# Performance work log

Hardware: AMD Instinct MI355X
Metric: run time of the kernel (lower is better)

The kernel has to match this reference:

```python
"""Two-layer hybrid streaming-encoder trunk, YOCO-style dual path.

Layer 0 (self-decoder half): adaLN-modulated pre-RMSNorm -> chunked attention with a
learned, clipped relative-position bias over a band of the own chunk plus 8 previous
chunks -> residual; adaLN-modulated pre-RMSNorm -> gated MLP with a causal depthwise
convolution (width 3) between up-projection and activation -> residual.
After the last A layer (including its channel mixer) one shared MLA key/value set
(compressed latent -> per-head nope keys and values, plus one decoupled rotary key)
is built from the residual stream.
Layer 1 (cross-decoder half): adaLN-modulated pre-RMSNorm -> multi-head latent
attention (own low-rank query path) against the shared K/V with a block-causal chunk
mask -> residual; conv gated MLP -> residual. Final RMSNorm.

Inputs: x (BATCH, SEQ, D_MODEL) f32, c (BATCH, D_MODEL) f32, positions (BATCH, SEQ) int32,
plus parameters. Output: (BATCH, SEQ, D_MODEL).
"""
import jax, jax.numpy as jnp
from jax import lax

D_MODEL = 1024
BATCH = 2
SEQ = 8192
DEPTH = 2

CHUNK = 64
N_A_LAYERS = max(1, DEPTH // 2)
N_B_LAYERS = DEPTH - N_A_LAYERS
A_HEADS = 16
A_HEAD_DIM = D_MODEL // A_HEADS
A_LEFT_CHUNKS = 8
A_BAND = (A_LEFT_CHUNKS + 1) * CHUNK
A_MAX_REL = 2 * CHUNK
B_HEADS = 16
B_NOPE_DIM = 64
B_ROPE_DIM = 32
B_V_DIM = 64
B_Q_LORA = 384
B_KV_LORA = 256
ROPE_THETA = 10000.0
Q_BLOCK = 128
FFN_DIM = 2816
CONV_WIDTH = 3
NORM_EPS = 1e-6
NEG_INF = -1e30


def rms_norm(x, g):
    xf = x.astype(jnp.float32)
    y = xf * lax.rsqrt(jnp.mean(xf * xf, axis=-1, keepdims=True) + NORM_EPS)
    return (y * g.astype(jnp.float32)).astype(x.dtype)


def modulate(x, shift, scale):
    return x * (1.0 + scale[:, None, :]) + shift[:, None, :]


def rope_tables(positions):
    half = B_ROPE_DIM // 2
    inv_freq = jnp.power(jnp.float32(ROPE_THETA),
                         -jnp.arange(half, dtype=jnp.float32) * (2.0 / B_ROPE_DIM))
    ang = positions.astype(jnp.float32)[..., None] * inv_freq
    return jnp.cos(ang), jnp.sin(ang)


def apply_rope(t, cos, sin):
    half = t.shape[-1] // 2
    tf = t.astype(jnp.float32)
    t1, t2 = tf[..., :half], tf[..., half:]
    return jnp.concatenate([t1 * cos - t2 * sin, t2 * cos + t1 * sin], axis=-1).astype(t.dtype)


def chunk_rel_attention(hn, wqkv, wo, rel_bias):
    B, S, _ = hn.shape
    nc = S // CHUNK
    qkv = (hn @ wqkv).reshape(B, S, 3, A_HEADS, A_HEAD_DIM)
    q, k, v = qkv[:, :, 0], qkv[:, :, 1], qkv[:, :, 2]
    pad = A_LEFT_CHUNKS * CHUNK
    kp = jnp.pad(k, ((0, 0), (pad, 0), (0, 0), (0, 0)))
    vp = jnp.pad(v, ((0, 0), (pad, 0), (0, 0), (0, 0)))
    qi = jnp.arange(CHUNK)[:, None]
    kj = jnp.arange(A_BAND)[None, :]
    rel = jnp.clip(qi + pad - kj, -A_MAX_REL, A_MAX_REL) + A_MAX_REL
    bias = rel_bias.astype(jnp.float32)[:, rel]
    scale = A_HEAD_DIM ** -0.5
    band_idx = jnp.arange(A_BAND)

    def one_chunk(n):
        start = n * CHUNK
        qc = lax.dynamic_slice_in_dim(q, start, CHUNK, axis=1)
        kc = lax.dynamic_slice_in_dim(kp, start, A_BAND, axis=1)
        vc = lax.dynamic_slice_in_dim(vp, start, A_BAND, axis=1)
        s = jnp.einsum('bqhd,bkhd->bhqk', qc, kc).astype(jnp.float32) * scale + bias[None]
        valid = (start - pad + band_idx) >= 0
        s = jnp.where(valid[None, None, None, :], s, NEG_INF)
        p = jax.nn.softmax(s, axis=-1).astype(vc.dtype)
        return jnp.einsum('bhqk,bkhd->bqhd', p, vc)

    o = lax.map(one_chunk, jnp.arange(nc))
    o = jnp.moveaxis(o, 0, 1).reshape(B, S, A_HEADS * A_HEAD_DIM)
    return o @ wo


def shared_kv(h, c_act, kv_mod_w, kv_mod_b, kv_norm_g, wdkv, kv_lat_norm_g, wuk, wuv, wkr, cos, sin):
    B, S, _ = h.shape
    shift, scale = jnp.split(c_act @ kv_mod_w + kv_mod_b, 2, axis=-1)
    hn = modulate(rms_norm(h, kv_norm_g), shift, scale)
    ckv = rms_norm(hn @ wdkv, kv_lat_norm_g)
    k_nope = (ckv @ wuk).reshape(B, S, B_HEADS, B_NOPE_DIM)
    v = (ckv @ wuv).reshape(B, S, B_HEADS, B_V_DIM)
    k_rope = apply_rope(hn @ wkr, cos, sin)
    return k_nope, k_rope, v


def mla_attention(hn, wdq, q_norm_g, wuq, wqr, wo, k_nope, k_rope, v, cos, sin):
    B, S, _ = hn.shape
    cq = rms_norm(hn @ wdq, q_norm_g)
    q_nope = (cq @ wuq).reshape(B, S, B_HEADS, B_NOPE_DIM)
    q_rope = apply_rope((cq @ wqr).reshape(B, S, B_HEADS, B_ROPE_DIM),
                        cos[:, :, None, :], sin[:, :, None, :])
    key_chunk = jnp.arange(S) // CHUNK
    scale = (B_NOPE_DIM + B_ROPE_DIM) ** -0.5

    def one_block(i):
        start = i * Q_BLOCK
        qn = lax.dynamic_slice_in_dim(q_nope, start, Q_BLOCK, axis=1)
        qr = lax.dynamic_slice_in_dim(q_rope, start, Q_BLOCK, axis=1)
        s = (jnp.einsum('bqhd,bkhd->bhqk', qn, k_nope).astype(jnp.float32)
             + jnp.einsum('bqhd,bkd->bhqk', qr, k_rope).astype(jnp.float32)) * scale
        q_chunk = (start + jnp.arange(Q_BLOCK)) // CHUNK
        mask = key_chunk[None, :] <= q_chunk[:, None]
        s = jnp.where(mask[None, None], s, NEG_INF)
        p = jax.nn.softmax(s, axis=-1).astype(v.dtype)
        return jnp.einsum('bhqk,bkhd->bqhd', p, v)

    o = lax.map(one_block, jnp.arange(S // Q_BLOCK))
    o = jnp.moveaxis(o, 0, 1).reshape(B, S, B_HEADS * B_V_DIM)
    return o @ wo


def conv_ffn(hn, win, conv_w, conv_b, wout):
    S = hn.shape[1]
    u = hn @ win
    up = jnp.pad(u, ((0, 0), (CONV_WIDTH - 1, 0), (0, 0)))
    y = conv_b
    for tap in range(CONV_WIDTH):
        y = y + up[:, tap:tap + S] * conv_w[tap]
    gate, val = jnp.split(y, 2, axis=-1)
    return (jax.nn.silu(gate) * val) @ wout


def setup_inputs(seed: int = 0) -> dict:
    key = jax.random.key(seed)
    ks = iter(jax.random.split(key, 40))
    D = D_MODEL

    def nrm(shape, scale):
        return jax.random.normal(next(ks), shape, jnp.float32) * scale

    def gain(shape):
        return 1.0 + nrm(shape, 0.02)

    x = nrm((BATCH, SEQ, D), 1.0)
    c = nrm((BATCH, D), 1.0)
    positions = (jnp.arange(SEQ, dtype=jnp.int32)[None, :]
                 + jax.random.randint(next(ks), (BATCH, 1), 0, 4096, dtype=jnp.int32))
    return {
        "x": x,
        "c": c,
        "positions": positions,
        "mod_w": nrm((DEPTH, D, 6 * D), 0.5 * D ** -0.5),
        "mod_b": nrm((DEPTH, 6 * D), 0.02),
        "norm1_g": gain((DEPTH, D)),
        "norm2_g": gain((DEPTH, D)),
        "a_wqkv": nrm((N_A_LAYERS, D, 3 * A_HEADS * A_HEAD_DIM), D ** -0.5),
        "a_wo": nrm((N_A_LAYERS, A_HEADS * A_HEAD_DIM, D), (A_HEADS * A_HEAD_DIM) ** -0.5),
        "a_rel_bias": nrm((N_A_LAYERS, A_HEADS, 2 * A_MAX_REL + 1), 0.5),
        "kv_mod_w": nrm((D, 2 * D), 0.5 * D ** -0.5),
        "kv_mod_b": nrm((2 * D,), 0.02),
        "kv_norm_g": gain((D,)),
        "b_wdkv": nrm((D, B_KV_LORA), D ** -0.5),
        "b_kv_lat_norm_g": gain((B_KV_LORA,)),
        "b_wuk": nrm((B_KV_LORA, B_HEADS * B_NOPE_DIM), B_KV_LORA ** -0.5),
        "b_wuv": nrm((B_KV_LORA, B_HEADS * B_V_DIM), B_KV_LORA ** -0.5),
        "b_wkr": nrm((D, B_ROPE_DIM), D ** -0.5),
        "b_wdq": nrm((N_B_LAYERS, D, B_Q_LORA), D ** -0.5),
        "b_q_norm_g": gain((N_B_LAYERS, B_Q_LORA)),
        "b_wuq": nrm((N_B_LAYERS, B_Q_LORA, B_HEADS * B_NOPE_DIM), B_Q_LORA ** -0.5),
        "b_wqr": nrm((N_B_LAYERS, B_Q_LORA, B_HEADS * B_ROPE_DIM), B_Q_LORA ** -0.5),
        "b_wo": nrm((N_B_LAYERS, B_HEADS * B_V_DIM, D), (B_HEADS * B_V_DIM) ** -0.5),
        "f_win": nrm((DEPTH, D, 2 * FFN_DIM), D ** -0.5),
        "f_conv_w": nrm((DEPTH, CONV_WIDTH, 2 * FFN_DIM), CONV_WIDTH ** -0.5),
        "f_conv_b": nrm((DEPTH, 2 * FFN_DIM), 0.02),
        "f_wout": nrm((DEPTH, FFN_DIM, D), FFN_DIM ** -0.5),
        "final_g": gain((D,)),
    }


def reference(x, c, positions, mod_w, mod_b, norm1_g, norm2_g, a_wqkv, a_wo, a_rel_bias,
              kv_mod_w, kv_mod_b, kv_norm_g, b_wdkv, b_kv_lat_norm_g, b_wuk, b_wuv, b_wkr,
              b_wdq, b_q_norm_g, b_wuq, b_wqr, b_wo, f_win, f_conv_w, f_conv_b, f_wout, final_g):
    c_act = jax.nn.silu(c)
    cos, sin = rope_tables(positions)
    h = x
    kv = None
    for l in range(DEPTH):
        mod = c_act @ mod_w[l] + mod_b[l]
        sh1, sc1, g1, sh2, sc2, g2 = jnp.split(mod, 6, axis=-1)
        hn = modulate(rms_norm(h, norm1_g[l]), sh1, sc1)
        if l < N_A_LAYERS:
            mix = chunk_rel_attention(hn, a_wqkv[l], a_wo[l], a_rel_bias[l])
        else:
            j = l - N_A_LAYERS
            mix = mla_attention(hn, b_wdq[j], b_q_norm_g[j], b_wuq[j], b_wqr[j], b_wo[j],
                                kv[0], kv[1], kv[2], cos, sin)
        h = h + g1[:, None, :] * mix
        hn = modulate(rms_norm(h, norm2_g[l]), sh2, sc2)
        h = h + g2[:, None, :] * conv_ffn(hn, f_win[l], f_conv_w[l], f_conv_b[l], f_wout[l])
        if l == N_A_LAYERS - 1:
            kv = shared_kv(h, c_act, kv_mod_w, kv_mod_b, kv_norm_g, b_wdkv, b_kv_lat_norm_g,
                           b_wuk, b_wuv, b_wkr, cos, sin)
    return rms_norm(h, final_g)
```

## Files before the change

### kernel.hip

```cpp
#include <hip/hip_runtime.h>
#include <hip/hip_cooperative_groups.h>
#include <cstdio>
#include <cstdint>
#ifndef REP_MLA
#define REP_MLA 1
#endif
#ifndef REP_ATTA
#define REP_ATTA 1
#endif
#ifndef REP_FFNIN
#define REP_FFNIN 1
#endif
#ifndef REP_QKV
#define REP_QKV 1
#endif
#ifndef REP_P0
#define REP_P0 1
#endif
#ifndef EXTRA_SYNCS
#define EXTRA_SYNCS 0
#endif
#ifndef REP_NORM1
#define REP_NORM1 1
#endif
// ... 228 lines not shown
        const int row0 = u.pm * BM + wr * 64 + fr, cl = wc * 32 + 4 * fq;
        const bool second = u.pn >= 4; const int ct = (second ? u.pn - 4 : u.pn) * 256; bf16_t* O = second ? O1 : O0; constexpr int ld = DM;
#pragma unroll
        for (int ai = 0; ai < 2; ++ai)
#pragma unroll
            for (int m = 0; m < 4; ++m) { const int row = row0 + ai * HALF + m * 16; float rs;
                if (ISQ) { const f32x4 a = *(const f32x4*)(ssq + (size_t)row * 8), b2 = *(const f32x4*)(ssq + (size_t)row * 8 + 4);
                    rs = __builtin_amdgcn_rsqf((((a[0] + a[1]) + (a[2] + a[3])) + ((b2[0] + b2[1]) + (b2[2] + b2[3]))) * (1.0f / QL) + EPS) * QS_B; }
                else { const f32x4 a = *(const f32x4*)(ssq + (size_t)row * 4); rs = __builtin_amdgcn_rsqf(((a[0] + a[1]) + (a[2] + a[3])) * (1.0f / KVL) + EPS); }
                asm volatile("" : "+v"(rs) :: "memory");
                if (ISQ && second) {
                    const f32x4 c = *(const f32x4*)(cosT + (size_t)row * 16 + 4 * fq), s = *(const f32x4*)(sinT + (size_t)row * 16 + 4 * fq);
#pragma unroll
                    for (int bj = 0; bj < 2; ++bj) { const f32x4 t1 = acc[ai][bj][m][0] * rs, t2 = acc[ai][bj][m][1] * rs;
                        const f32x4 o1 = t1 * c - t2 * s, o2 = t2 * c + t1 * s;
                        u32x2 w1, w2; w1.x = cvt_pk_bf16(o1[0], o1[1]); w1.y = cvt_pk_bf16(o1[2], o1[3]); w2.x = cvt_pk_bf16(o2[0], o2[1]); w2.y = cvt_pk_bf16(o2[2], o2[3]);
                        bf16_t* p = O + (size_t)row * ld + ct + bj * HALF + cl; *(u32x2*)p = w1; *(u32x2*)(p + 16) = w2; asm volatile("" ::: "memory"); }
                } else {
#pragma unroll
                    for (int bj = 0; bj < 2; ++bj)
#pragma unroll
                        for (int n = 0; n < 2; ++n) { const f32x4 v = acc[ai][bj][m][n] * rs; u32x2 w; w.x = cvt_pk_bf16(v[0], v[1]); w.y = cvt_pk_bf16(v[2], v[3]);
                            *(u32x2*)(O + (size_t)row * ld + ct + bj * HALF + cl + n * 16) = w; }
                }
                asm volatile("" ::: "memory"); }
    }
};
template <class Epi, class Sched, bool ALIGN_EPI = false, bool SP2 = false>
__device__ __forceinline__ void gemm_phase(PG8_LAS unsigned char* lds, const int K, const Sched& S, const Epi& E) {
    int tid_ = threadIdx.x; asm volatile("" : "+v"(tid_));
    const int tid = tid_, wid = __builtin_amdgcn_readfirstlane(tid >> 6), lane = tid & 63, wr = wid >> 2, wc = wid & 3, fr = lane & 15, fq = lane >> 4;
    const int nt = K / BK;
    unsigned voffA[2], voffB[2];
#pragma unroll
    for (int i = 0; i < 2; ++i) { int R, C; stage_rc(tid * 16 + i * 8192, R, C); const int Rb = Epi::PERM ? ((R & ~31) + perm32(R & 31)) : R;
        voffA[i] = (unsigned)(R * K + C) * 2u; voffB[i] = (unsigned)(Rb * K + C) * 2u; }
    const size_t kstep = (size_t)(BK * 2);
    const size_t hstep = (size_t)HALF * K * 2;
    const unsigned ldsw = (unsigned)wid * 1024u;
    const int aoff = lds_byte(wr * 64 + fr, fq * 8), boff = lds_byte(wc * 32 + fr, fq * 8);
#define PG8_SA(b, h) (((b) * 2 + (h)) * HTB)
#define PG8_SB(b, h) ((4 + (b) * 2 + (h)) * HTB)
#define PG8_STAGE(bufoff, gbase, voff) do { _Pragma("unroll") for (int _i = 0; _i < 2; ++_i) \
        __builtin_amdgcn_global_load_lds((const unsigned*)((const char*)(gbase) + (voff)[_i]), (PG8_LAS unsigned*)(lds + (bufoff) + ldsw + _i * 8192), 16, 0, 0); } while (0)
#define PG8_LDA(dst, b, h) do { _Pragma("unroll") for (int m = 0; m < 4; ++m) _Pragma("unroll") for (int k = 0; k < 2; ++k) dst[m][k] = *(const PG8_LAS bf16x8*)(lds + PG8_SA(b, h) + aoff + m * 2048 + k * 1024); } while (0)
#define PG8_LDB(dst, b, h) do { _Pragma("unroll") for (int n = 0; n < 2; ++n) _Pragma("unroll") for (int k = 0; k < 2; ++k) dst[n][k] = *(const PG8_LAS bf16x8*)(lds + PG8_SB(b, h) + boff + n * 2048 + k * 1024); } while (0)
#define PG8_MMA(ai, bj, At, Bt) do { __builtin_amdgcn_s_setprio(1); _Pragma("unroll") for (int m = 0; m < 4; ++m) _Pragma("unroll") for (int n = 0; n < 2; ++n) _Pragma("unroll") for (int k = 0; k < 2; ++k) \
        acc[ai][bj][m][n] = __builtin_amdgcn_mfma_f32_16x16x32_bf16(Bt[n][k], At[m][k], acc[ai][bj][m][n], 0, 0, 0); __builtin_amdgcn_s_setprio(0); } while (0)
#define PG8_WAIT_V(n) asm volatile("s_waitcnt vmcnt(" #n ")" ::: "memory")
#define PG8_WAIT_L(n) asm volatile("s_waitcnt lgkmcnt(" #n ")" ::: "memory")
#define PG8_BAR __builtin_amdgcn_s_barrier()
#define PG8_SCHED __builtin_amdgcn_sched_barrier(0)
    Unit cur, nxt; int ui = 0;
    if (!S.next(0, cur)) return;
    f32x4 acc[2][2][4][2];
#pragma unroll
    for (int a = 0; a < 2; ++a)
#pragma unroll
        for (int b = 0; b < 2; ++b)
#pragma unroll
            for (int m = 0; m < 4; ++m)
#pragma unroll
                for (int n = 0; n < 2; ++n) acc[a][b][m][n] = (f32x4){0.f, 0.f, 0.f, 0.f};
    bf16x8 At[4][2], B0[2][2], B1[2][2];
    const char* cA = S.abase(cur); const char* cB = S.bbase(cur);
    if constexpr (SP2) {
        PG8_STAGE(PG8_SB(0, 0), cB, voffB); PG8_STAGE(PG8_SB(0, 1), cB + hstep, voffB); PG8_STAGE(PG8_SA(0, 0), cA, voffA); PG8_STAGE(PG8_SA(0, 1), cA + hstep, voffA);
        if (wr == 1) PG8_BAR;
        PG8_WAIT_V(2); PG8_BAR;
        PG8_STAGE(PG8_SB(1, 0), cB + kstep, voffB); PG8_STAGE(PG8_SA(1, 0), cA + kstep, voffA); PG8_STAGE(PG8_SB(1, 1), cB + hstep + kstep, voffB);
        PG8_WAIT_V(6); PG8_BAR;
    } else {
        PG8_STAGE(PG8_SB(0, 0), cB, voffB); PG8_STAGE(PG8_SA(0, 0), cA, voffA); PG8_STAGE(PG8_SB(0, 1), cB + hstep, voffB); PG8_STAGE(PG8_SA(0, 1), cA + hstep, voffA);
        if (wr == 1) PG8_BAR;
        PG8_WAIT_V(4); PG8_BAR;
        PG8_STAGE(PG8_SB(1, 0), cB + kstep, voffB); PG8_STAGE(PG8_SA(1, 0), cA + kstep, voffA); PG8_STAGE(PG8_SB(1, 1), cB + hstep + kstep, voffB);
        PG8_WAIT_V(6); PG8_BAR;
    }
    for (;;) {
        const bool has_next = S.next(ui + 1, nxt);
        const char* nA = has_next ? S.abase(nxt) : cA; const char* nB = has_next ? S.bbase(nxt) : cB;
        for (int t = 0; t < nt; t += 2) {
            const bool last = (t == nt - 2);
            const char* a1 = cA + (size_t)(t + 1) * kstep;
            const char* a2 = last ? nA : cA + (size_t)(t + 2) * kstep; const char* b2 = last ? nB : cB + (size_t)(t + 2) * kstep;
            const char* a3 = a2 + kstep; const char* b3 = b2 + kstep;
            if constexpr (SP2) {
            PG8_LDB(B0, 0, 0); PG8_LDB(B1, 0, 1); PG8_SCHED; PG8_LDA(At, 0, 0); PG8_STAGE(PG8_SA(1, 1), a1 + hstep, voffA);
            PG8_WAIT_V(8); PG8_WAIT_L(0); PG8_BAR; PG8_MMA(0, 0, At, B0); PG8_MMA(0, 1, At, B1); PG8_BAR; PG8_SCHED;
            PG8_LDA(At, 0, 1); PG8_STAGE(PG8_SB(0, 0), b2, voffB); PG8_STAGE(PG8_SB(0, 1), b2 + hstep, voffB); PG8_STAGE(PG8_SA(0, 0), a2, voffA);
            PG8_WAIT_V(8); PG8_WAIT_L(0); PG8_BAR; PG8_MMA(1, 0, At, B0); PG8_MMA(1, 1, At, B1); PG8_BAR; PG8_SCHED;
            PG8_LDB(B0, 1, 0); PG8_LDB(B1, 1, 1); PG8_SCHED; PG8_LDA(At, 1, 0); PG8_STAGE(PG8_SA(0, 1), a2 + hstep, voffA);
            PG8_WAIT_V(8); PG8_WAIT_L(0); PG8_BAR; PG8_MMA(0, 0, At, B0); PG8_MMA(0, 1, At, B1); PG8_BAR; PG8_SCHED;
            PG8_LDA(At, 1, 1); PG8_STAGE(PG8_SB(1, 0), b3, voffB); PG8_STAGE(PG8_SB(1, 1), b3 + hstep, voffB); PG8_STAGE(PG8_SA(1, 0), a3, voffA);
            PG8_WAIT_V(8); PG8_WAIT_L(0); PG8_BAR; PG8_MMA(1, 0, At, B0); PG8_MMA(1, 1, At, B1); PG8_BAR; PG8_SCHED;
            } else {
            PG8_LDB(B0, 0, 0); PG8_SCHED; PG8_LDA(At, 0, 0); PG8_STAGE(PG8_SA(1, 1), a1 + hstep, voffA);
            PG8_WAIT_L(8); PG8_BAR; PG8_WAIT_L(0); PG8_MMA(0, 0, At, B0); PG8_BAR; PG8_SCHED;
            PG8_LDB(B1, 0, 1); PG8_STAGE(PG8_SB(0, 0), b2, voffB);
            PG8_BAR; PG8_WAIT_L(0); PG8_MMA(0, 1, At, B1); PG8_BAR;
            PG8_LDA(At, 0, 1); PG8_STAGE(PG8_SA(0, 0), a2, voffA);
            PG8_BAR; PG8_WAIT_L(0); PG8_MMA(1, 0, At, B0); PG8_BAR; PG8_SCHED;
            PG8_STAGE(PG8_SB(0, 1), b2 + hstep, voffB);
            PG8_WAIT_V(6); PG8_BAR; PG8_MMA(1, 1, At, B1); PG8_BAR;
            PG8_LDB(B0, 1, 0); PG8_SCHED; PG8_LDA(At, 1, 0); PG8_STAGE(PG8_SA(0, 1), a2 + hstep, voffA);
            PG8_WAIT_L(8); PG8_BAR; PG8_WAIT_L(0); PG8_MMA(0, 0, At, B0); PG8_BAR; PG8_SCHED;
            PG8_LDB(B1, 1, 1); PG8_STAGE(PG8_SB(1, 0), b3, voffB);
            PG8_BAR; PG8_WAIT_L(0); PG8_MMA(0, 1, At, B1); PG8_BAR;
            PG8_LDA(At, 1, 1); PG8_STAGE(PG8_SA(1, 0), a3, voffA);
            PG8_BAR; PG8_WAIT_L(0); PG8_MMA(1, 0, At, B0); PG8_BAR; PG8_SCHED;
            PG8_STAGE(PG8_SB(1, 1), b3 + hstep, voffB);
            PG8_WAIT_V(6); PG8_BAR; PG8_MMA(1, 1, At, B1); PG8_BAR;
            }
        }
        if constexpr (ALIGN_EPI) { if (wr == 0) PG8_BAR; }
        E(acc, cur, wr, wc, fr, fq, lds);
        if (!has_next) break;
#pragma unroll
        for (int a = 0; a < 2; ++a)
#pragma unroll
            for (int b = 0; b < 2; ++b)
#pragma unroll
                for (int m = 0; m < 4; ++m)
#pragma unroll
                    for (int n = 0; n < 2; ++n) acc[a][b][m][n] = (f32x4){0.f, 0.f, 0.f, 0.f};
        cur = nxt; cA = nA; cB = nB; ++ui;
        if constexpr (ALIGN_EPI) { if (wr == 1) PG8_BAR; }
    }
    PG8_WAIT_V(0);
    if constexpr (!ALIGN_EPI) { if (wr == 0) PG8_BAR; }
    PG8_BAR;
#undef PG8_SA
#undef PG8_SB
#undef PG8_STAGE
#undef PG8_LDA
#undef PG8_LDB
#undef PG8_MMA
#undef PG8_WAIT_V
#undef PG8_WAIT_L
#undef PG8_BAR
#undef PG8_SCHED
}
}
namespace att {
__device__ __forceinline__ int crow(int r, int hi) { return (r & 3) + 8 * (r >> 2) + 4 * hi; }
typedef short v4i16_t __attribute__((ext_vector_type(4)));
__device__ __forceinline__ s16x4 vtr(const LAS unsigned char* p) { return __builtin_bit_cast(s16x4, __builtin_amdgcn_ds_read_tr16_b64_v4i16((LAS v4i16_t*)p)); }
#define MFMA32(a, b, c) __builtin_amdgcn_mfma_f32_32x32x16_bf16((a), (b), (c), 0, 0, 0)

template <int DQK, bool BIAS, int NB>
__device__ __forceinline__ void attn_unit(LAS unsigned char* lds, int b, int h, int q0, const bf16_t* Qn, const bf16_t* Qr, const bf16_t* Kn, const bf16_t* Kr,
                                          const bf16_t* Vg, bf16_t* Og, const float* biasg) {
    constexpr int NC = DQK / 8, KSZ = NC * 1024, ND = DQK / 16;
    constexpr int OFF_V = 2 * KSZ, OFF_WSF = OFF_V + 3 * 8192, OFF_BT = OFF_WSF + 8 * 64 * NB * 4;
    int tid_ = threadIdx.x; asm volatile("" : "+v"(tid_));
    const int tid = tid_, lane = tid & 63, r32 = lane & 31, hi = lane >> 5; const int wid = __builtin_amdgcn_readfirstlane(tid >> 6);
    const bool grpA = wid < 4;
    const size_t rowbase = (size_t)b * SEQ;
    const int qw = q0 + wid * 32 * NB;
    const int cwv = qw >> 6, c0 = q0 >> 6;
    const int tlo = BIAS ? (c0 - 8 > 0 ? c0 - 8 : 0) : 0, thi = c0 + 4 * NB;
    const int wlo = BIAS ? (cwv - 8 > 0 ? cwv - 8 : 0) : 0, whi = cwv;
    LAS float* wsf = (LAS float*)(lds + OFF_WSF) + wid * 64 * NB;
    LAS float* bt = (LAS float*)(lds + OFF_BT);
    bf16x8 qf[NB][ND];
#pragma unroll
    for (int nb = 0; nb < NB; ++nb) {
        const size_t qrow = rowbase + qw + nb * 32 + r32;
#pragma unroll
        for (int d0 = 0; d0 < 4; ++d0) qf[nb][d0] = *(const bf16x8*)(Qn + qrow * DM + h * 64 + d0 * 16 + hi * 8);
        if constexpr (DQK == 96) {
#pragma unroll
            for (int d0 = 4; d0 < 6; ++d0) qf[nb][d0] = *(const bf16x8*)(Qr + qrow * DM + h * 32 + (d0 - 4) * 16 + hi * 8);
        }
    }
    if constexpr (BIAS) { for (int i = tid; i < 257; i += 512) bt[i] = biasg[i] * LOG2E; }
    const int ka_key = tid / NC, ka_c = tid % NC, kb_key = (tid + 512) / NC, kb_c = (tid + 512) % NC, v_key = tid >> 3, v_c = tid & 7;
    const bool has_kb = (DQK == 96) && (tid < 256);
    const int ka_dst = ka_c * 1024 + ka_key * 16, kb_dst = kb_c * 1024 + kb_key * 16;
    const int v_dst = (v_c >> 2) * 4096 + (v_key >> 4) * 1024 + (v_key & 15) * 64 + (v_c & 3) * 16;
    const bf16_t* pa_src = (ka_c < 8) ? Kn + (rowbase + ka_key) * DM + h * 64 + ka_c * 8 : Kr + (rowbase + ka_key) * ROPE + (ka_c - 8) * 8;
    const bf16_t* pb_src = (kb_c < 8) ? Kn + (rowbase + kb_key) * DM + h * 64 + kb_c * 8 : Kr + (rowbase + kb_key) * ROPE + (kb_c - 8) * 8;
    const int pa_step = (ka_c < 8) ? 64 * DM : 64 * ROPE, pb_step = (kb_c < 8) ? 64 * DM : 64 * ROPE;
    const bf16_t* pv_src = Vg + (rowbase + v_key) * DM + h * 64 + v_c * 8;
    u32x4 ra, rb, rv;
#define ATT_LOAD(t) do { ra = *(const u32x4*)(pa_src + (size_t)(t) * pa_step); if (has_kb) rb = *(const u32x4*)(pb_src + (size_t)(t) * pb_step); rv = *(const u32x4*)(pv_src + (size_t)(t) * 64 * DM); } while (0)
#define ATT_STORE(kbuf, vbuf) do { *(LAS u32x4*)(lds + (kbuf) * KSZ + ka_dst) = ra; if (has_kb) *(LAS u32x4*)(lds + (kbuf) * KSZ + kb_dst) = rb; \
        *(LAS u32x4*)(lds + OFF_V + (vbuf) * 8192 + v_dst) = rv; } while (0)
    rb = (u32x4){0u, 0u, 0u, 0u};
    ATT_LOAD(tlo); ATT_STORE(0, 0);
    __syncthreads();
    float mrun[NB], lrun[NB]; f32x16 o0[NB], o1[NB], p[NB]; u32x4 pw[NB][2];
#pragma unroll
    for (int nb = 0; nb < NB; ++nb) { mrun[nb] = 0.f; lrun[nb] = 0.f; o0[nb] = (f32x16){}; o1[nb] = (f32x16){}; p[nb] = (f32x16){}; pw[nb][0] = (u32x4){0u, 0u, 0u, 0u}; pw[nb][1] = (u32x4){0u, 0u, 0u, 0u}; }
    const int vrd = (4 * hi + ((lane & 15) >> 2)) * 64 + ((lane >> 4) & 1) * 32 + (lane & 3) * 8;
#define ATT_QK(kbuf, half) do { const LAS unsigned char* Kb = lds + (kbuf) * KSZ + hi * 1024 + ((half) * 32 + r32) * 16; \
    _Pragma("unroll") for (int nb = 0; nb < NB; ++nb) p[nb] = (f32x16){}; \
    _Pragma("unroll") for (int d0 = 0; d0 < ND; ++d0) { const bf16x8 k0 = *(const LAS bf16x8*)(Kb + d0 * 2048); \
        _Pragma("unroll") for (int nb = 0; nb < NB; ++nb) p[nb] = MFMA32(k0, qf[nb][d0], p[nb]); } } while (0)
#define ATT_PV(vbuf, half) do { const LAS unsigned char* Vb = lds + OFF_V + (vbuf) * 8192 + vrd + (half) * 2048; \
    _Pragma("unroll") for (int ks = 0; ks < 2; ++ks) { \
        const s16x4 a0 = vtr(Vb + ks * 1024), a1 = vtr(Vb + ks * 1024 + 512), c0_ = vtr(Vb + 4096 + ks * 1024), c1_ = vtr(Vb + 4096 + ks * 1024 + 512); \
        const bf16x8 v0 = (bf16x8){a0[0], a0[1], a0[2], a0[3], a1[0], a1[1], a1[2], a1[3]}, v1 = (bf16x8){c0_[0], c0_[1], c0_[2], c0_[3], c1_[0], c1_[1], c1_[2], c1_[3]}; \
        _Pragma("unroll") for (int nb = 0; nb < NB; ++nb) { const bf16x8 pa = __builtin_bit_cast(bf16x8, pw[nb][ks]); o0[nb] = MFMA32(pa, v0, o0[nb]); o1[nb] = MFMA32(pa, v1, o1[nb]); } } } while (0)
#define ATT_SOFTMAX(ts, half) do { \
    _Pragma("unroll") for (int nb = 0; nb < NB; ++nb) { \
        if constexpr (BIAS) { const int dbase = qw + nb * 32 - (ts) * 64 - (half) * 32; \
            if (dbase - 31 >= 128) { const float cb = bt[256]; _Pragma("unroll") for (int i = 0; i < 16; ++i) p[nb][i] += cb; } \
            else { _Pragma("unroll") for (int i = 0; i < 16; ++i) { const int d = dbase + r32 - crow(i, hi); p[nb][i] += bt[(d < 128 ? d : 128) + 128]; } } } \
        float ra_ = fmaxf(fmaxf(p[nb][0], p[nb][1]), p[nb][2]), rb_ = fmaxf(fmaxf(p[nb][3], p[nb][4]), p[nb][5]); \
        _Pragma("unroll") for (int i = 6; i < 14; i += 4) { ra_ = fmaxf(fmaxf(ra_, p[nb][i]), p[nb][i + 1]); rb_ = fmaxf(fmaxf(rb_, p[nb][i + 2]), p[nb][i + 3]); } \
        float rm = fmaxf(fmaxf(ra_, rb_), fmaxf(p[nb][14], p[nb][15])); \
        rm = fmaxf(rm, lane_read(rm, lane ^ 32)); \
        if ((ts) == wlo && (half) == 0) { mrun[nb] = rm; } \
        else if (__any(rm > mrun[nb] + 8.0f)) { \
            const float dl = fmaxf(rm - mrun[nb], 0.f); const float al = __builtin_amdgcn_exp2f(-dl); mrun[nb] += dl; lrun[nb] *= al; \
            if (hi == 0) wsf[nb * 64 + r32] = al; \
            _Pragma("unroll") for (int i = 0; i < 16; ++i) { const float a = wsf[nb * 64 + crow(i, hi)]; o0[nb][i] *= a; o1[nb][i] *= a; } } \
        float ls0 = 0.f, ls1 = 0.f; const float mm = mrun[nb]; \
        _Pragma("unroll") for (int i = 0; i < 16; i += 2) { p[nb][i] = __builtin_amdgcn_exp2f(p[nb][i] - mm); p[nb][i + 1] = __builtin_amdgcn_exp2f(p[nb][i + 1] - mm); ls0 += p[nb][i]; ls1 += p[nb][i + 1]; } \
        lrun[nb] += ls0 + ls1; \
        _Pragma("unroll") for (int k = 0; k < 4; ++k) { pw[nb][0][k] = cvt_pk_bf16(p[nb][2 * k], p[nb][2 * k + 1]); pw[nb][1][k] = cvt_pk_bf16(p[nb][8 + 2 * k], p[nb][8 + 2 * k + 1]); } } } while (0)

#define ATT_LOOP(BODY) do { int kcur = 0, vcur = 0, vprv = 2;     \
    for (int t = tlo; t <= thi; ++t) { \
        const bool more = (t + 1 < thi); \
        if (more) ATT_LOAD(t + 1); \
        const bool vp = (t - 1 >= wlo) && (t - 1 <= whi), vc = (t >= wlo) && (t <= whi); \
        BODY \
        const int vnxt = (vcur == 2) ? 0 : vcur + 1; \
        if (more) ATT_STORE(kcur ^ 1, vnxt); \
        __syncthreads(); \
        kcur ^= 1; vprv = vcur; vcur = vnxt; } } while (0)
    if (grpA) { ATT_LOOP( if (vp) ATT_PV(vprv, 1); if (vc) { ATT_QK(kcur, 0); ATT_SOFTMAX(t, 0); ATT_PV(vcur, 0); ATT_QK(kcur, 1); ATT_SOFTMAX(t, 1); } ); }
    else      { ATT_LOOP( if (vp) { ATT_SOFTMAX(t - 1, 1); ATT_PV(vprv, 1); } if (vc) { ATT_QK(kcur, 0); ATT_SOFTMAX(t, 0); ATT_PV(vcur, 0); ATT_QK(kcur, 1); } ); }
#undef ATT_LOOP
#undef ATT_LOAD
#undef ATT_STORE
#undef ATT_QK
#undef ATT_PV
#undef ATT_SOFTMAX
#pragma unroll
    for (int nb = 0; nb < NB; ++nb) {
        float lt = lrun[nb]; lt += lane_read(lt, lane ^ 32);
        if (hi == 0) wsf[nb * 64 + 32 + r32] = lt;
        bf16_t* Ow = Og + (rowbase + qw + nb * 32) * DM + h * 64 + r32;
#pragma unroll
        for (int i = 0; i < 16; ++i) { const int q = crow(i, hi); const float rl = __builtin_amdgcn_rcpf(wsf[nb * 64 + 32 + q]);
            const unsigned w0 = cvt_pk_bf16(o0[nb][i] * rl, 0.f), w1 = cvt_pk_bf16(o1[nb][i] * rl, 0.f);
            Ow[(size_t)q * DM] = (bf16_t)(w0 & 0xffffu); Ow[(size_t)q * DM + 32] = (bf16_t)(w1 & 0xffffu); }
    }
    __syncthreads();
}
#undef MFMA32
}
__device__ const float INV_FREQ[16] = {1.000000000e+00f, 5.623413324e-01f, 3.162277639e-01f, 1.778279394e-01f, 1.000000015e-01f, 5.623413250e-02f, 3.162277490e-02f, 1.778279431e-02f,
                                       9.999999776e-03f, 5.623413250e-03f, 3.162277630e-03f, 1.778279431e-03f, 1.000000047e-03f, 5.623413017e-04f, 3.162277571e-04f, 1.778279402e-04f};
__device__ __forceinline__ unsigned f2bf(float f) { unsigned u = __builtin_bit_cast(unsigned, f); return (u + 0x7fffu + ((u >> 16) & 1u)) >> 16; }
__device__ __forceinline__ unsigned pk2(float lo, float hi) { return f2bf(lo) | (f2bf(hi) << 16); }

struct Params { const void* in[28]; float* out; unsigned char* ws; };
__device__ __forceinline__ const void* karg(int i) { int z = 0; asm volatile("" : "+s"(z)); const void* const* kp = (const void* const*)__builtin_amdgcn_kernarg_segment_ptr(); return kp[i + z]; }
#define KIN(i) ((const float*)karg(i))
#define KOUT ((float*)karg(28))
#define KWS(off) ((unsigned char*)karg(29) + (off))

__device__ __forceinline__ void transpose_item(const float* W, int K, int N, bf16_t* WT, int mode, int row_off, const float* kscale, LAS float* scr, int item, int lane) {
    const int nblk = N / 32, kb = item / nblk, nb = item % nblk, k0 = 64 * kb, n0 = 32 * nb;
#pragma unroll 8
    for (int i = 0; i < 32; ++i) { const int kk = 2 * i + (lane >> 5); float v = W[(size_t)(k0 + kk) * N + n0 + (lane & 31)]; if (kscale) v *= kscale[k0 + kk]; scr[kk * 33 + (lane & 31)] = v; }
    asm volatile("s_waitcnt lgkmcnt(0)" ::: "memory");
    const int c = lane & 7;
#pragma unroll
    for (int j = 0; j < 4; ++j) { const int n = (lane >> 3) + 8 * j; const LAS float* s = scr + (8 * c) * 33 + n;
        u32x4 o; o.x = pk2(s[0 * 33], s[1 * 33]); o.y = pk2(s[2 * 33], s[3 * 33]); o.z = pk2(s[4 * 33], s[5 * 33]); o.w = pk2(s[6 * 33], s[7 * 33]);
        const int nn = n0 + n; int drow;
        if (mode == 0) drow = row_off + nn; else { const int jj = nn < FFN ? nn : nn - FFN; drow = 256 * (jj >> 7) + (nn < FFN ? 0 : 128) + (jj & 127); }
        *(u32x4*)(WT + (size_t)drow * K + k0 + 8 * c) = o; }
    asm volatile("s_waitcnt lgkmcnt(0)" ::: "memory");
}

__device__ __forceinline__ void p0_prologue(LAS unsigned char* lds, int G, int bx) {
    int tid_ = threadIdx.x; asm volatile("" : "+v"(tid_));
    const int tid = tid_, lane = tid & 63; const int wid = __builtin_amdgcn_readfirstlane(tid >> 6);
    unsigned char* ws = KWS(0);
    float* modv = (float*)(ws + WS_MODV);
    {
        LAS float* ca = (LAS float*)lds; LAS float* red = ca + 2048;
        const float* c = KIN(1);
        for (int i = tid; i < 2048; i += 512) { const float v = c[i]; ca[i] = v / (1.0f + __expf(-v)); }
        __syncthreads();
        for (int item = bx; item < 224; item += G) {
            const int col = item * 64; const float* W; const float* bias; float* out; int N, ostride;
            if (col < 12288) { const int l = col / 6144, cc = col % 6144; W = KIN(3) + (size_t)l * 1024 * 6144 + cc; N = 6144; bias = KIN(4) + l * 6144 + cc; out = modv + (size_t)l * 2 * 6144 + cc; ostride = 6144; }
            else { const int cc = col - 12288; W = KIN(10) + cc; N = 2048; bias = KIN(11) + cc; out = modv + 24576 + cc; ostride = 2048; }
            float a0 = 0.f, a1 = 0.f; const int kb = wid * 128;
#pragma unroll 16
            for (int k = 0; k < 128; ++k) { const float w = W[(size_t)(kb + k) * N + lane]; a0 += ca[kb + k] * w; a1 += ca[1024 + kb + k] * w; }
            red[(wid * 2 + 0) * 64 + lane] = a0; red[(wid * 2 + 1) * 64 + lane] = a1;
            __syncthreads();
            if (tid < 128) { const int bb = tid >> 6, ln = tid & 63; float s = 0.f;
#pragma unroll
                for (int w = 0; w < 8; ++w) s += red[(w * 2 + bb) * 64 + ln];
                out[(size_t)bb * ostride + ln] = s + bias[ln]; }
            __syncthreads();
        }
    }
    __syncthreads();
    {
        LAS float* scr = (LAS float*)(lds + wid * 16384);
        const int gw = bx * 8 + wid, NGW = G * 8;
        bf16_t* WQKV = (bf16_t*)(ws + WS_WQKV); bf16_t* WO = (bf16_t*)(ws + WS_WO); bf16_t* WIN = (bf16_t*)(ws + WS_WIN); bf16_t* WOUT = (bf16_t*)(ws + WS_WOUT);
        bf16_t* WLD = (bf16_t*)(ws + WS_WLD); bf16_t* WKVUP = (bf16_t*)(ws + WS_WKVUP); bf16_t* WQUP = (bf16_t*)(ws + WS_WQUP); bf16_t* BWO = (bf16_t*)(ws + WS_BWO);
        constexpr int NITEMS = 1536 + 512 + 2 * 2816 + 2 * 1408 + 128 + 16 + 192 + 128 + 128 + 192 + 96 + 512;
        for (int it = gw; it < NITEMS; it += NGW) {
            int r = it;
            if (r < 1536) { transpose_item(KIN(7), 1024, 3072, WQKV, 0, 0, nullptr, scr, r, lane); continue; } r -= 1536;
            if (r < 512) { transpose_item(KIN(8), 1024, 1024, WO, 0, 0, nullptr, scr, r, lane); continue; } r -= 512;
            if (r < 5632) { const int l = r / 2816; transpose_item(KIN(23) + (size_t)l * 1024 * FFN2, 1024, FFN2, WIN + (size_t)l * FFN2 * 1024, 1, 0, nullptr, scr, r % 2816, lane); continue; } r -= 5632;
            if (r < 2816) { const int l = r / 1408; transpose_item(KIN(26) + (size_t)l * FFN * 1024, FFN, 1024, WOUT + (size_t)l * 1024 * FFN, 0, 0, nullptr, scr, r % 1408, lane); continue; } r -= 2816;
            if (r < 128) { transpose_item(KIN(13), 1024, 256, WLD, 0, 0, nullptr, scr, r, lane); continue; } r -= 128;
            if (r < 16) { transpose_item(KIN(17), 1024, 32, WLD, 0, 256, nullptr, scr, r, lane); continue; } r -= 16;
            if (r < 192) { transpose_item(KIN(18), 1024, 384, WLD, 0, 512, nullptr, scr, r, lane); continue; } r -= 192;
            if (r < 128) { transpose_item(KIN(15), 256, 1024, WKVUP, 0, 0, KIN(14), scr, r, lane); continue; } r -= 128;
            if (r < 128) { transpose_item(KIN(16), 256, 1024, WKVUP, 0, 1024, KIN(14), scr, r, lane); continue; } r -= 128;
            if (r < 192) { transpose_item(KIN(20), 384, 1024, WQUP, 0, 0, KIN(19), scr, r, lane); continue; } r -= 192;
            if (r < 96) { transpose_item(KIN(21), 384, 512, WQUP, 0, 1024, KIN(19), scr, r, lane); continue; } r -= 96;
            transpose_item(KIN(22), 1024, 1024, BWO, 0, 0, nullptr, scr, r, lane);
        }
        const int gt = bx * 512 + tid, NGT = G * 512;
        for (int i = gt; i < 352 * 128; i += NGT) { const int rr = i >> 7, piece = i & 127; const int row = rr < 224 ? 288 + rr : 896 + (rr - 224);
            *(u32x4*)(WLD + (size_t)row * 1024 + piece * 8) = (u32x4){0u, 0u, 0u, 0u}; }
        const int* pos = (const int*)karg(2); float* cosT = (float*)(ws + WS_COS); float* sinT = (float*)(ws + WS_SIN);
        for (int i = gt; i < T * 16; i += NGT) { const int t = i >> 4, j = i & 15; const float ang = (float)pos[t] * INV_FREQ[j];
            const double rev = (double)ang * 0.15915494309189535; const float fr = (float)(rev - rint(rev));
            cosT[i] = __builtin_amdgcn_cosf(fr); sinT[i] = __builtin_amdgcn_sinf(fr); }
    }
}

__device__ __forceinline__ float row_rstd(const float* xrow, int lane, f32x4 (&v)[4]) {
    float s = 0.f;
#pragma unroll
    for (int j = 0; j < 4; ++j) { v[j] = ((const f32x4*)xrow)[64 * j + lane]; s += (v[j].x * v[j].x + v[j].y * v[j].y) + (v[j].z * v[j].z + v[j].w * v[j].w); }
    return __builtin_amdgcn_rsqf(wave_sum(s, lane) * (1.0f / DM) + EPS);
}
__device__ __forceinline__ void mod_store(const f32x4 (&v)[4], float rstd, const float* g, const float* sh, const float* sc, bf16_t* orow, int lane) {
#pragma unroll
    for (int j = 0; j < 4; ++j) { const f32x4 gg = ((const f32x4*)g)[64 * j + lane], ss = ((const f32x4*)sh)[64 * j + lane], cc = ((const f32x4*)sc)[64 * j + lane];
        const f32x4 y = (v[j] * rstd * gg) * (cc + 1.0f) + ss;
        u32x2 w; w.x = cvt_pk_bf16(y.x, y.y); w.y = cvt_pk_bf16(y.z, y.w); ((u32x2*)orow)[64 * j + lane] = w; }
}
#define XB_TMO      128
#define XB_XCNT(j)  (256  + 64 * (j))
#define XB_XSUB(j)  (1280 + 64 * (j))
#define XB_XGEN(j)  (2304 + 64 * (j))
#define XB_TOP      3328
#define XB_TOPGEN   3392
#define XCD_BAR_WORDS 3456
#define XB_SPIN_CAP (1u << 18)

__device__ __forceinline__ unsigned xb_ld(unsigned* p)              { return __hip_atomic_load(p, __ATOMIC_RELAXED, __HIP_MEMORY_SCOPE_AGENT); }
__device__ __forceinline__ unsigned xb_add(unsigned* p, unsigned v) { return __hip_atomic_fetch_add(p, v, __ATOMIC_RELAXED, __HIP_MEMORY_SCOPE_AGENT); }
__device__ __forceinline__ unsigned xb_xcc_id() { return (unsigned)__builtin_amdgcn_s_getreg((3 << 11) | 20) & 0xFu; }
#define XB_SPIN(cond, bar) do { unsigned _sp = 0; while (cond) { __builtin_amdgcn_s_sleep(1); \
    if ((++_sp & 255u) == 0u) { if (xb_ld(&(bar)[XB_TMO])) break; if (_sp > XB_SPIN_CAP) { atomicAdd(&(bar)[XB_TMO], 1u); break; } } } } while (0)

struct XcdBarrier {
    unsigned* bar; unsigned x;
    volatile LAS unsigned* st;
};

__device__ __forceinline__ XcdBarrier xcd_barrier_post(unsigned* bar, volatile LAS unsigned* st) {
    XcdBarrier b; b.bar = bar; b.x = xb_xcc_id(); b.st = st;
    if (threadIdx.x == 0) (void)xb_add(&bar[XB_XCNT(b.x)], 1u);
    return b;
}
__device__ __forceinline__ void xcd_barrier_complete(unsigned* bar, unsigned x, unsigned& nloc, unsigned& nx) {
    const unsigned G = gridDim.x * gridDim.y * gridDim.z;
    unsigned sum, cnt, mine, sp = 0u;
    for (;;) {
        sum = 0u; cnt = 0u; mine = 0u;
#pragma unroll
        for (unsigned j = 0; j < 16; ++j) { const unsigned c = xb_ld(&bar[XB_XCNT(j)]); sum += c; cnt += (c > 0u) ? 1u : 0u; mine = (j == x) ? c : mine; }
        if (sum == G) break;
        __builtin_amdgcn_s_sleep(1);
        if ((++sp & 255u) == 0u) { if (xb_ld(&bar[XB_TMO])) break; if (sp > XB_SPIN_CAP) { atomicAdd(&bar[XB_TMO], 1u); break; } }
    }
    nloc = mine > 0u ? mine : 1u; nx = cnt > 0u ? cnt : 1u;
}

__device__ __forceinline__ void xcd_barrier(const XcdBarrier& b) {
    asm volatile("s_waitcnt vmcnt(0)" ::: "memory");
    __syncthreads();
    if (threadIdx.x == 0) {
// ... 130 lines not shown
```

Measured before the change: 1.766 ms.

## Replace staggered two-group attention pipeline with simple double-buffered full-tile loop

Removes the skewed wave-group schedule, where half the waves deferred softmax and PV of the second 32-key half to the next iteration using a triple-buffered V. Each key tile is now processed as a full 64-key step: QK for both halves, one combined softmax, then PV, with double-buffered K and V. It adds explicit sched_barrier-separated software prefetch of LDS fragments for both the MFMA and ds_read_tr loops. This cuts LDS use and control overhead, but gives up the cross-wave overlap of softmax and MFMA work between the two groups.

```diff
diff --git a/kernel.hip b/kernel.hip
--- a/kernel.hip
+++ b/kernel.hip
@@ -404,10 +404,9 @@
 __device__ __forceinline__ void attn_unit(LAS unsigned char* lds, int b, int h, int q0, const bf16_t* Qn, const bf16_t* Qr, const bf16_t* Kn, const bf16_t* Kr,
                                           const bf16_t* Vg, bf16_t* Og, const float* biasg) {
     constexpr int NC = DQK / 8, KSZ = NC * 1024, ND = DQK / 16;
-    constexpr int OFF_V = 2 * KSZ, OFF_WSF = OFF_V + 3 * 8192, OFF_BT = OFF_WSF + 8 * 64 * NB * 4;
+    constexpr int OFF_V = 2 * KSZ, OFF_WSF = OFF_V + 16384, OFF_BT = OFF_WSF + 8 * 64 * NB * 4;
     int tid_ = threadIdx.x; asm volatile("" : "+v"(tid_));
     const int tid = tid_, lane = tid & 63, r32 = lane & 31, hi = lane >> 5; const int wid = __builtin_amdgcn_readfirstlane(tid >> 6);
-    const bool grpA = wid < 4;
     const size_t rowbase = (size_t)b * SEQ;
     const int qw = q0 + wid * 32 * NB;
     const int cwv = qw >> 6, c0 = q0 >> 6;
@@ -437,61 +436,90 @@
     const bf16_t* pv_src = Vg + (rowbase + v_key) * DM + h * 64 + v_c * 8;
     u32x4 ra, rb, rv;
 #define ATT_LOAD(t) do { ra = *(const u32x4*)(pa_src + (size_t)(t) * pa_step); if (has_kb) rb = *(const u32x4*)(pb_src + (size_t)(t) * pb_step); rv = *(const u32x4*)(pv_src + (size_t)(t) * 64 * DM); } while (0)
-#define ATT_STORE(kbuf, vbuf) do { *(LAS u32x4*)(lds + (kbuf) * KSZ + ka_dst) = ra; if (has_kb) *(LAS u32x4*)(lds + (kbuf) * KSZ + kb_dst) = rb; \
-        *(LAS u32x4*)(lds + OFF_V + (vbuf) * 8192 + v_dst) = rv; } while (0)
+#define ATT_STORE(buf) do { *(LAS u32x4*)(lds + (buf) * KSZ + ka_dst) = ra; if (has_kb) *(LAS u32x4*)(lds + (buf) * KSZ + kb_dst) = rb; \
+        *(LAS u32x4*)(lds + OFF_V + (buf) * 8192 + v_dst) = rv; } while (0)
     rb = (u32x4){0u, 0u, 0u, 0u};
-    ATT_LOAD(tlo); ATT_STORE(0, 0);
+    ATT_LOAD(tlo); ATT_STORE(0);
     __syncthreads();
-    float mrun[NB], lrun[NB]; f32x16 o0[NB], o1[NB], p[NB]; u32x4 pw[NB][2];
-#pragma unroll
-    for (int nb = 0; nb < NB; ++nb) { mrun[nb] = 0.f; lrun[nb] = 0.f; o0[nb] = (f32x16){}; o1[nb] = (f32x16){}; p[nb] = (f32x16){}; pw[nb][0] = (u32x4){0u, 0u, 0u, 0u}; pw[nb][1] = (u32x4){0u, 0u, 0u, 0u}; }
+    float mrun[NB], lrun[NB]; f32x16 o0[NB], o1[NB];
+#pragma unroll
+    for (int nb = 0; nb < NB; ++nb) { mrun[nb] = 0.f; lrun[nb] = 0.f; o0[nb] = (f32x16){}; o1[nb] = (f32x16){}; }
     const int vrd = (4 * hi + ((lane & 15) >> 2)) * 64 + ((lane >> 4) & 1) * 32 + (lane & 3) * 8;
-#define ATT_QK(kbuf, half) do { const LAS unsigned char* Kb = lds + (kbuf) * KSZ + hi * 1024 + ((half) * 32 + r32) * 16; \
-    _Pragma("unroll") for (int nb = 0; nb < NB; ++nb) p[nb] = (f32x16){}; \
-    _Pragma("unroll") for (int d0 = 0; d0 < ND; ++d0) { const bf16x8 k0 = *(const LAS bf16x8*)(Kb + d0 * 2048); \
-        _Pragma("unroll") for (int nb = 0; nb < NB; ++nb) p[nb] = MFMA32(k0, qf[nb][d0], p[nb]); } } while (0)
-#define ATT_PV(vbuf, half) do { const LAS unsigned char* Vb = lds + OFF_V + (vbuf) * 8192 + vrd + (half) * 2048; \
-    _Pragma("unroll") for (int ks = 0; ks < 2; ++ks) { \
-        const s16x4 a0 = vtr(Vb + ks * 1024), a1 = vtr(Vb + ks * 1024 + 512), c0_ = vtr(Vb + 4096 + ks * 1024), c1_ = vtr(Vb + 4096 + ks * 1024 + 512); \
-        const bf16x8 v0 = (bf16x8){a0[0], a0[1], a0[2], a0[3], a1[0], a1[1], a1[2], a1[3]}, v1 = (bf16x8){c0_[0], c0_[1], c0_[2], c0_[3], c1_[0], c1_[1], c1_[2], c1_[3]}; \
-        _Pragma("unroll") for (int nb = 0; nb < NB; ++nb) { const bf16x8 pa = __builtin_bit_cast(bf16x8, pw[nb][ks]); o0[nb] = MFMA32(pa, v0, o0[nb]); o1[nb] = MFMA32(pa, v1, o1[nb]); } } } while (0)
-#define ATT_SOFTMAX(ts, half) do { \
-    _Pragma("unroll") for (int nb = 0; nb < NB; ++nb) { \
-        if constexpr (BIAS) { const int dbase = qw + nb * 32 - (ts) * 64 - (half) * 32; \
-            if (dbase - 31 >= 128) { const float cb = bt[256]; _Pragma("unroll") for (int i = 0; i < 16; ++i) p[nb][i] += cb; } \
-            else { _Pragma("unroll") for (int i = 0; i < 16; ++i) { const int d = dbase + r32 - crow(i, hi); p[nb][i] += bt[(d < 128 ? d : 128) + 128]; } } } \
-        float ra_ = fmaxf(fmaxf(p[nb][0], p[nb][1]), p[nb][2]), rb_ = fmaxf(fmaxf(p[nb][3], p[nb][4]), p[nb][5]); \
-        _Pragma("unroll") for (int i = 6; i < 14; i += 4) { ra_ = fmaxf(fmaxf(ra_, p[nb][i]), p[nb][i + 1]); rb_ = fmaxf(fmaxf(rb_, p[nb][i + 2]), p[nb][i + 3]); } \
-        float rm = fmaxf(fmaxf(ra_, rb_), fmaxf(p[nb][14], p[nb][15])); \
-        rm = fmaxf(rm, lane_read(rm, lane ^ 32)); \
-        if ((ts) == wlo && (half) == 0) { mrun[nb] = rm; } \
-        else if (__any(rm > mrun[nb] + 8.0f)) { \
-            const float dl = fmaxf(rm - mrun[nb], 0.f); const float al = __builtin_amdgcn_exp2f(-dl); mrun[nb] += dl; lrun[nb] *= al; \
-            if (hi == 0) wsf[nb * 64 + r32] = al; \
-            _Pragma("unroll") for (int i = 0; i < 16; ++i) { const float a = wsf[nb * 64 + crow(i, hi)]; o0[nb][i] *= a; o1[nb][i] *= a; } } \
-        float ls0 = 0.f, ls1 = 0.f; const float mm = mrun[nb]; \
-        _Pragma("unroll") for (int i = 0; i < 16; i += 2) { p[nb][i] = __builtin_amdgcn_exp2f(p[nb][i] - mm); p[nb][i + 1] = __builtin_amdgcn_exp2f(p[nb][i + 1] - mm); ls0 += p[nb][i]; ls1 += p[nb][i + 1]; } \
-        lrun[nb] += ls0 + ls1; \
-        _Pragma("unroll") for (int k = 0; k < 4; ++k) { pw[nb][0][k] = cvt_pk_bf16(p[nb][2 * k], p[nb][2 * k + 1]); pw[nb][1][k] = cvt_pk_bf16(p[nb][8 + 2 * k], p[nb][8 + 2 * k + 1]); } } } while (0)
-
-#define ATT_LOOP(BODY) do { int kcur = 0, vcur = 0, vprv = 2;     \
-    for (int t = tlo; t <= thi; ++t) { \
-        const bool more = (t + 1 < thi); \
-        if (more) ATT_LOAD(t + 1); \
-        const bool vp = (t - 1 >= wlo) && (t - 1 <= whi), vc = (t >= wlo) && (t <= whi); \
-        BODY \
-        const int vnxt = (vcur == 2) ? 0 : vcur + 1; \
-        if (more) ATT_STORE(kcur ^ 1, vnxt); \
-        __syncthreads(); \
-        kcur ^= 1; vprv = vcur; vcur = vnxt; } } while (0)
-    if (grpA) { ATT_LOOP( if (vp) ATT_PV(vprv, 1); if (vc) { ATT_QK(kcur, 0); ATT_SOFTMAX(t, 0); ATT_PV(vcur, 0); ATT_QK(kcur, 1); ATT_SOFTMAX(t, 1); } ); }
-    else      { ATT_LOOP( if (vp) { ATT_SOFTMAX(t - 1, 1); ATT_PV(vprv, 1); } if (vc) { ATT_QK(kcur, 0); ATT_SOFTMAX(t, 0); ATT_PV(vcur, 0); ATT_QK(kcur, 1); } ); }
-#undef ATT_LOOP
+    for (int t = tlo; t < thi; ++t) {
+        const int cur = (t - tlo) & 1;
+        const bool more = (t + 1 < thi);
+        if (more) ATT_LOAD(t + 1);
+        if (t >= wlo && t <= whi) {
+            const LAS unsigned char* Kb = lds + cur * KSZ + hi * 1024 + r32 * 16;
+            const LAS unsigned char* Vb = lds + OFF_V + cur * 8192 + vrd;
+            f32x16 p0[NB], p1[NB];
+#pragma unroll
+            for (int nb = 0; nb < NB; ++nb) { p0[nb] = (f32x16){}; p1[nb] = (f32x16){}; }
+            {
+                bf16x8 k0 = *(const LAS bf16x8*)(Kb), k1 = *(const LAS bf16x8*)(Kb + 512);
+#pragma unroll
+                for (int d0 = 0; d0 < ND; ++d0) {
+                    bf16x8 n0 = k0, n1 = k1;
+                    if (d0 + 1 < ND) { n0 = *(const LAS bf16x8*)(Kb + (d0 + 1) * 2048); n1 = *(const LAS bf16x8*)(Kb + (d0 + 1) * 2048 + 512); }
+                    __builtin_amdgcn_sched_barrier(0);
+#pragma unroll
+                    for (int nb = 0; nb < NB; ++nb) { p0[nb] = MFMA32(k0, qf[nb][d0], p0[nb]); p1[nb] = MFMA32(k1, qf[nb][d0], p1[nb]); }
+                    __builtin_amdgcn_sched_barrier(0);
+                    k0 = n0; k1 = n1;
+                }
+            }
+            u32x4 pw[NB][4];
+#pragma unroll
+            for (int nb = 0; nb < NB; ++nb) {
+                if constexpr (BIAS) {
+                    const int dbase = qw + nb * 32 - t * 64;
+                    if (dbase - 63 >= 128) { const float cb = bt[256];
+#pragma unroll
+                        for (int i = 0; i < 16; ++i) { p0[nb][i] += cb; p1[nb][i] += cb; } }
+                    else {
+#pragma unroll
+                        for (int i = 0; i < 16; ++i) { const int d = dbase + r32 - crow(i, hi); const int i0 = (d < 128 ? d : 128) + 128, i1 = (d - 32 < 128 ? d - 32 : 128) + 128;
+                            p0[nb][i] += bt[i0]; p1[nb][i] += bt[i1]; }
+                    }
+                }
+                float ra_ = fmaxf(fmaxf(p0[nb][0], p1[nb][0]), p0[nb][1]), rb_ = fmaxf(fmaxf(p1[nb][1], p0[nb][2]), p1[nb][2]);
+#pragma unroll
+                for (int i = 3; i < 15; i += 2) { ra_ = fmaxf(fmaxf(ra_, p0[nb][i]), p1[nb][i]); rb_ = fmaxf(fmaxf(rb_, p0[nb][i + 1]), p1[nb][i + 1]); }
+                float rm = fmaxf(fmaxf(ra_, rb_), fmaxf(p0[nb][15], p1[nb][15]));
+                rm = fmaxf(rm, lane_read(rm, lane ^ 32));
+                if (t == wlo) { mrun[nb] = rm; }
+                else if (__any(rm > mrun[nb] + 8.0f)) {
+                    const float dl = fmaxf(rm - mrun[nb], 0.f); const float al = __builtin_amdgcn_exp2f(-dl); mrun[nb] += dl; lrun[nb] *= al;
+                    if (hi == 0) wsf[nb * 64 + r32] = al;
+#pragma unroll
+                    for (int i = 0; i < 16; ++i) { const float a = wsf[nb * 64 + crow(i, hi)]; o0[nb][i] *= a; o1[nb][i] *= a; }
+                }
+                float ls0 = 0.f, ls1 = 0.f; const float mm = mrun[nb];
+#pragma unroll
+                for (int i = 0; i < 16; ++i) { p0[nb][i] = __builtin_amdgcn_exp2f(p0[nb][i] - mm); p1[nb][i] = __builtin_amdgcn_exp2f(p1[nb][i] - mm); ls0 += p0[nb][i]; ls1 += p1[nb][i]; }
+                lrun[nb] += ls0 + ls1;
+#pragma unroll
+                for (int k = 0; k < 4; ++k) { pw[nb][0][k] = cvt_pk_bf16(p0[nb][2 * k], p0[nb][2 * k + 1]); pw[nb][1][k] = cvt_pk_bf16(p0[nb][8 + 2 * k], p0[nb][8 + 2 * k + 1]);
+                    pw[nb][2][k] = cvt_pk_bf16(p1[nb][2 * k], p1[nb][2 * k + 1]); pw[nb][3][k] = cvt_pk_bf16(p1[nb][8 + 2 * k], p1[nb][8 + 2 * k + 1]); }
+            }
+            {
+                s16x4 a0 = vtr(Vb), a1 = vtr(Vb + 512), c0_ = vtr(Vb + 4096), c1_ = vtr(Vb + 4096 + 512);
+#pragma unroll
+                for (int ks = 0; ks < 4; ++ks) {
+                    const bf16x8 v0 = (bf16x8){a0[0], a0[1], a0[2], a0[3], a1[0], a1[1], a1[2], a1[3]}, v1 = (bf16x8){c0_[0], c0_[1], c0_[2], c0_[3], c1_[0], c1_[1], c1_[2], c1_[3]};
+                    if (ks + 1 < 4) { a0 = vtr(Vb + (ks + 1) * 1024); a1 = vtr(Vb + (ks + 1) * 1024 + 512); c0_ = vtr(Vb + 4096 + (ks + 1) * 1024); c1_ = vtr(Vb + 4096 + (ks + 1) * 1024 + 512); }
+                    __builtin_amdgcn_sched_barrier(0);
+#pragma unroll
+                    for (int nb = 0; nb < NB; ++nb) { const bf16x8 pa = __builtin_bit_cast(bf16x8, pw[nb][ks]); o0[nb] = MFMA32(pa, v0, o0[nb]); o1[nb] = MFMA32(pa, v1, o1[nb]); }
+                    __builtin_amdgcn_sched_barrier(0);
+                }
+            }
+        }
+        if (more) ATT_STORE(cur ^ 1);
+        __syncthreads();
+    }
 #undef ATT_LOAD
 #undef ATT_STORE
-#undef ATT_QK
-#undef ATT_PV
-#undef ATT_SOFTMAX
 #pragma unroll
     for (int nb = 0; nb < NB; ++nb) {
         float lt = lrun[nb]; lt += lane_read(lt, lane ^ 32);
```

Result: faster. 1.685 ms (-4.6%).
